# Kernel optimization log

Measured on AMD Instinct MI355X. Metric: run time of the kernel, lower is better.

The kernel has to match this reference:

```python
"""Hybrid parallel-head-group backbone for a flow-matching generator over latent tokens.

Two consecutive layers of one trunk. Each layer is a single adaLN-modulated mixer sub-layer whose
mixing width (= D_MODEL) is split into three head groups that read the same normalised input through
ONE combined input projection and write through ONE output projection:
  A: grouped-query attention, per-head RMS-normalised q/k, 2-D axial rotary (row/col of a GRID_W grid)
  B: short gated convolution  y = B * conv_w3(C * (W_in x)), centred depthwise width-3
  C: differential attention (two softmax maps, learned lambda, per-head sub-RMSNorm), 2-D axial rotary
Each branch is widened Mamba-style by a SiLU gate path of its own width.
Context tokens (CTX_LEN) are an un-noised prefix through the same weights, modulated by c_ctx, reading only
context; latent tokens attend in one softmax to all latent keys plus all context keys.

Inputs:  x (BATCH, SEQ, D_MODEL), c (BATCH, D_MODEL), ctx (BATCH, CTX_LEN, D_MODEL), c_ctx (D_MODEL,)
Output:  (BATCH, SEQ, D_MODEL) latent stream after the final RMSNorm.
"""
import math
import jax, jax.numpy as jnp
from jax import lax

D_MODEL = 4096
BATCH = 2
SEQ = 4096
DEPTH = 2

CTX_LEN = 256
GRID_W = 64
HEAD_DIM = 128
AXIS_DIM = HEAD_DIM // 2
ROPE_THETA = 10000.0
EPS = 1e-6
Q_BLOCK = 128
ATTN_SCALE = 1.0 / math.sqrt(HEAD_DIM)

A_WIDTH = D_MODEL // 2
A_HEADS = A_WIDTH // HEAD_DIM
A_KV_HEADS = A_HEADS // 4
A_GROUP = A_HEADS // A_KV_HEADS
B_WIDTH = D_MODEL // 4
CONV_K = 3
C_WIDTH = D_MODEL // 4
C_VDIM = 2 * HEAD_DIM
C_HEADS = C_WIDTH // C_VDIM
MIX_WIDTH = A_WIDTH + B_WIDTH + C_WIDTH

KA_COLS = A_KV_HEADS * HEAD_DIM
VA_COLS = A_KV_HEADS * HEAD_DIM
KC_COLS = C_HEADS * 2 * HEAD_DIM
VC_COLS = C_WIDTH
KV_COLS = KA_COLS + VA_COLS + KC_COLS + VC_COLS
QA_COLS = A_WIDTH
QC_COLS = C_HEADS * 2 * HEAD_DIM
REST_COLS = QA_COLS + QC_COLS + 3 * B_WIDTH + A_WIDTH + B_WIDTH + C_WIDTH
IN_COLS = KV_COLS + REST_COLS


def _split(u, sizes):
    idx, acc = [], 0
    for s in sizes[:-1]:
        acc += s
        idx.append(acc)
    return jnp.split(u, idx, axis=-1)


def _rms(x, g):
    xf = x.astype(jnp.float32)
    y = xf * lax.rsqrt(jnp.mean(xf * xf, axis=-1, keepdims=True) + EPS)
    return y.astype(x.dtype) * g


def _modulation(cvec, w_mod, b_mod):
    m = jax.nn.silu(cvec) @ w_mod + b_mod
    return jnp.split(m, 3, axis=-1)


def _axial_rope_tables(n):
    rows = n // GRID_W
    row = jnp.broadcast_to(jnp.arange(rows)[:, None], (rows, GRID_W)).reshape(-1)
    col = jnp.broadcast_to(jnp.arange(GRID_W)[None, :], (rows, GRID_W)).reshape(-1)
    inv = ROPE_THETA ** (-jnp.arange(0, AXIS_DIM, 2, dtype=jnp.float32) / AXIS_DIM)
    ar = row.astype(jnp.float32)[:, None] * inv
    ac = col.astype(jnp.float32)[:, None] * inv
    return (jnp.cos(ar), jnp.sin(ar), jnp.cos(ac), jnp.sin(ac))


def _rot(xp, cos, sin):
    x1, x2 = jnp.split(xp, 2, axis=-1)
    return jnp.concatenate([x1 * cos - x2 * sin, x2 * cos + x1 * sin], axis=-1)


def _apply_rope(x, tabs):
    shp = (x.shape[1],) + (1,) * (x.ndim - 3) + (AXIS_DIM // 2,)
    cr, sr, cc, sc = [t.reshape(shp).astype(x.dtype) for t in tabs]
    xr, xc = x[..., :AXIS_DIM], x[..., AXIS_DIM:]
    return jnp.concatenate([_rot(xr, cr, sr), _rot(xc, cc, sc)], axis=-1)


def _conv3(x, w):
    xp = jnp.pad(x, ((0, 0), (1, 1), (0, 0)))
    return xp[:, :-2] * w[0] + xp[:, 1:-1] * w[1] + xp[:, 2:] * w[2]


def _attend_gqa(q, k, v):
    s = jnp.einsum('bqkgd,bskd->bkgqs', q, k, preferred_element_type=jnp.float32) * ATTN_SCALE
    p = jax.nn.softmax(s, axis=-1).astype(v.dtype)
    return jnp.einsum('bkgqs,bskd->bqkgd', p, v)


def _attend_diff(q, k, v, lam):
    s = jnp.einsum('bqhcd,bshcd->bhcqs', q, k, preferred_element_type=jnp.float32) * ATTN_SCALE
    p = jax.nn.softmax(s, axis=-1)
    pd = (p[:, :, 0] - lam.astype(jnp.float32) * p[:, :, 1]).astype(v.dtype)
    return jnp.einsum('bhqs,bshe->bqhe', pd, v)


def _sweep_blocks(fn, q):
    b, s = q.shape[:2]
    nb = s // Q_BLOCK
    qb = jnp.moveaxis(q.reshape((b, nb, Q_BLOCK) + q.shape[2:]), 1, 0)
    ob = lax.map(fn, qb)
    return jnp.moveaxis(ob, 0, 1).reshape((b, s) + ob.shape[3:])


def _prep_kv(ukv, k_norm_a, tabs):
    b, t = ukv.shape[:2]
    ka, va, kc, vc = _split(ukv, [KA_COLS, VA_COLS, KC_COLS, VC_COLS])
    ka = _rms(ka.reshape(b, t, A_KV_HEADS, HEAD_DIM), k_norm_a)
    va = va.reshape(b, t, A_KV_HEADS, HEAD_DIM)
    kc = kc.reshape(b, t, C_HEADS, 2, HEAD_DIM)
    vc = vc.reshape(b, t, C_HEADS, C_VDIM)
    if tabs is not None:
        ka = _apply_rope(ka, tabs)
        kc = _apply_rope(kc, tabs)
    return ka, va, kc, vc


def _mix(urest, ka, va, kc, vc, q_norm_a, conv_w, lam, subln_g, lambda_init, w_out, tabs):
    b, t = urest.shape[:2]
    qa, qc, xb, bb, cb, za, zb, zc = _split(
        urest, [QA_COLS, QC_COLS, B_WIDTH, B_WIDTH, B_WIDTH, A_WIDTH, B_WIDTH, C_WIDTH])
    qa = _rms(qa.reshape(b, t, A_KV_HEADS, A_GROUP, HEAD_DIM), q_norm_a)
    qc = qc.reshape(b, t, C_HEADS, 2, HEAD_DIM)
    fa = lambda qblk: _attend_gqa(qblk, ka, va)
    fc = lambda qblk: _attend_diff(qblk, kc, vc, lam)
    if tabs is not None:
        qa = _apply_rope(qa, tabs)
        qc = _apply_rope(qc, tabs)
        oa = _sweep_blocks(fa, qa)
        oc = _sweep_blocks(fc, qc)
    else:
        oa = fa(qa)
        oc = fc(qc)
    oa = oa.reshape(b, t, A_WIDTH) * jax.nn.silu(za)
    yb = bb * _conv3(cb * xb, conv_w) * jax.nn.silu(zb)
    oc = (_rms(oc, subln_g) * (1.0 - lambda_init)).reshape(b, t, C_WIDTH) * jax.nn.silu(zc)
    return jnp.concatenate([oa, yb, oc], axis=-1) @ w_out


def setup_inputs(seed: int = 0) -> dict:
    key = jax.random.key(seed)
    ks = jax.random.split(key, 20)
    f32 = jnp.float32
    nrm = lambda k, shp: jax.random.normal(k, shp, f32)
    return {
        "x": nrm(ks[0], (BATCH, SEQ, D_MODEL)),
        "c": nrm(ks[1], (BATCH, D_MODEL)),
        "ctx": nrm(ks[2], (BATCH, CTX_LEN, D_MODEL)),
        "c_ctx": nrm(ks[3], (D_MODEL,)),
        "w_mod": nrm(ks[4], (DEPTH, D_MODEL, 3 * D_MODEL)) * (0.5 * D_MODEL ** -0.5),
        "b_mod": nrm(ks[5], (DEPTH, 3 * D_MODEL)) * 0.01,
        "norm_g": 1.0 + 0.02 * nrm(ks[6], (DEPTH, D_MODEL)),
        "w_in": nrm(ks[7], (DEPTH, D_MODEL, IN_COLS)) * D_MODEL ** -0.5,
        "q_norm_a": 1.0 + 0.02 * nrm(ks[8], (DEPTH, HEAD_DIM)),
        "k_norm_a": 1.0 + 0.02 * nrm(ks[9], (DEPTH, HEAD_DIM)),
        "conv_w": nrm(ks[10], (DEPTH, CONV_K, B_WIDTH)) * CONV_K ** -0.5,
        "lambda_q1": 0.1 * nrm(ks[11], (DEPTH, HEAD_DIM)),
        "lambda_k1": 0.1 * nrm(ks[12], (DEPTH, HEAD_DIM)),
        "lambda_q2": 0.1 * nrm(ks[13], (DEPTH, HEAD_DIM)),
        "lambda_k2": 0.1 * nrm(ks[14], (DEPTH, HEAD_DIM)),
        "subln_g": 1.0 + 0.02 * nrm(ks[15], (DEPTH, C_VDIM)),
        "w_out": nrm(ks[16], (DEPTH, MIX_WIDTH, D_MODEL)) * MIX_WIDTH ** -0.5,
        "final_g": 1.0 + 0.02 * nrm(ks[17], (D_MODEL,)),
    }


def reference(x, c, ctx, c_ctx, w_mod, b_mod, norm_g, w_in, q_norm_a, k_norm_a, conv_w,
              lambda_q1, lambda_k1, lambda_q2, lambda_k2, subln_g, w_out, final_g):
    tabs = _axial_rope_tables(x.shape[1])
    h, hc = x, ctx
    for i in range(DEPTH):
        update_ctx = i < DEPTH - 1
        lambda_init = 0.8 - 0.6 * math.exp(-0.3 * i)
        lam = (jnp.exp(jnp.sum(lambda_q1[i] * lambda_k1[i])) -
               jnp.exp(jnp.sum(lambda_q2[i] * lambda_k2[i])) + lambda_init)
        shift, scale, gate = [m[:, None, :] for m in _modulation(c, w_mod[i], b_mod[i])]
        cshift, cscale, cgate = _modulation(c_ctx, w_mod[i], b_mod[i])
        n = _rms(h, norm_g[i]) * (1.0 + scale) + shift
        nc = _rms(hc, norm_g[i]) * (1.0 + cscale) + cshift
        u = n @ w_in[i]
        uc = nc @ (w_in[i] if update_ctx else w_in[i][:, :KV_COLS])
        kvl = _prep_kv(u[..., :KV_COLS], k_norm_a[i], tabs)
        kvc = _prep_kv(uc[..., :KV_COLS], k_norm_a[i], None)
        ka, va, kc, vc = [jnp.concatenate([a, b_], axis=1) for a, b_ in zip(kvc, kvl)]
        out = _mix(u[..., KV_COLS:], ka, va, kc, vc, q_norm_a[i], conv_w[i], lam, subln_g[i],
                   lambda_init, w_out[i], tabs)
        if update_ctx:
            out_c = _mix(uc[..., KV_COLS:], *kvc, q_norm_a[i], conv_w[i], lam, subln_g[i],
                         lambda_init, w_out[i], None)
            hc = hc + cgate * out_c
        h = h + gate * out
    return _rms(h, final_g)
```

## Files before the change

### kernel.hip

```cpp
#include <hip/hip_runtime.h>
#include <hip/hip_bf16.h>
#include <cstdio>
#include <cstdint>

#ifndef MK_REP
#define MK_REP 0
#endif
#ifndef MK_AVAR
#define MK_AVAR 0
#endif
#ifndef MK_PER_PHASE
#define MK_PER_PHASE 0
#endif

__device__ __forceinline__ int hw_lane() { int l; asm volatile("v_mbcnt_lo_u32_b32 %0, -1, 0\n\tv_mbcnt_hi_u32_b32 %0, -1, %0" : "=&v"(l)); return l; }
namespace pg8 {
#define PG8_LAS __attribute__((address_space(3)))
typedef unsigned short bf16_t;
typedef short bf16x8 __attribute__((ext_vector_type(8)));
typedef float f32x4 __attribute__((ext_vector_type(4)));
typedef unsigned u32x4 __attribute__((ext_vector_type(4)));
constexpr int BM = 256, BK = 64, HALF = 128, HTB = HALF * BK * 2, STAGE_BYTES = 8 * HTB, NXCD = 8, WGM = 8;

__host__ __device__ __forceinline__ int lds_byte(int r, int c) { const int st = (r >> 4) * 2 + (c >> 5), rr = r & 15, cc = c & 31, ob = rr * 64 + cc * 2; return st * 1024 + (ob ^ (((ob >> 9) & 1) << 5)); }
// ... 295 lines not shown
}
__device__ __forceinline__ void pv_d0(f32x16* o, int vb, bf16x8 pa0, bf16x8 pa1, bf16x8 pa2, bf16x8 pa3) {
  pv_one<0>(o[0], vb, pa0, pa1, pa2, pa3); pv_one<1>(o[1], vb, pa0, pa1, pa2, pa3); pv_one<2>(o[2], vb, pa0, pa1, pa2, pa3); pv_one<3>(o[3], vb, pa0, pa1, pa2, pa3);
}

__device__ __forceinline__ float shx(float v, int mask, int lane) { return __int_as_float(__builtin_amdgcn_ds_bpermute((lane ^ mask) << 2, __float_as_int(v))); }
typedef int v8i32 __attribute__((ext_vector_type(8)));
constexpr float QS8 = 0.088388347648318440f * 1.4426950408889634f * 128.f;
template <bool F8OUT = false>
__device__ __forceinline__ void q_prep(bf16x8 (&qr)[8], const float* __restrict__ gn, const float* __restrict__ rope, int t, int hi, int lane, v8i32* q8 = nullptr) {
  float x[8][8];
#pragma unroll
  for (int d0 = 0; d0 < 8; ++d0) { const u32x4 w = *reinterpret_cast<const u32x4*>(&qr[d0]);
    x[d0][0] = __uint_as_float(w.x << 16); x[d0][1] = __uint_as_float(w.x & 0xffff0000u); x[d0][2] = __uint_as_float(w.y << 16); x[d0][3] = __uint_as_float(w.y & 0xffff0000u);
    x[d0][4] = __uint_as_float(w.z << 16); x[d0][5] = __uint_as_float(w.z & 0xffff0000u); x[d0][6] = __uint_as_float(w.w << 16); x[d0][7] = __uint_as_float(w.w & 0xffff0000u); }
  if (gn) {
    float ss = 0.f;
#pragma unroll
    for (int d0 = 0; d0 < 8; ++d0)
#pragma unroll
      for (int i = 0; i < 8; ++i) ss += x[d0][i] * x[d0][i];
    ss += shx(ss, 32, lane);
    const float rstd = 1.f / sqrtf(ss * (1.f / 128.f) + 1e-6f);
#pragma unroll
    for (int d0 = 0; d0 < 8; ++d0) { const float4 g0 = *(const float4*)(gn + d0 * 16 + hi * 8), g1 = *(const float4*)(gn + d0 * 16 + hi * 8 + 4);
      x[d0][0] *= rstd * g0.x; x[d0][1] *= rstd * g0.y; x[d0][2] *= rstd * g0.z; x[d0][3] *= rstd * g0.w; x[d0][4] *= rstd * g1.x; x[d0][5] *= rstd * g1.y; x[d0][6] *= rstd * g1.z; x[d0][7] *= rstd * g1.w; }
  }
  if (rope) {
#pragma unroll
    for (int hf = 0; hf < 2; ++hf) { const int pos = hf ? (t & 63) : (t >> 6);
#pragma unroll
      for (int q1 = 0; q1 < 2; ++q1) { const int jx = q1 * 16 + hi * 8;
        const float4 c0 = *(const float4*)(rope + pos * 32 + jx), c1 = *(const float4*)(rope + pos * 32 + jx + 4), s0 = *(const float4*)(rope + 2048 + pos * 32 + jx), s1 = *(const float4*)(rope + 2048 + pos * 32 + jx + 4);
        const float cs[8] = {c0.x, c0.y, c0.z, c0.w, c1.x, c1.y, c1.z, c1.w}, sn[8] = {s0.x, s0.y, s0.z, s0.w, s1.x, s1.y, s1.z, s1.w};
        const int da = hf * 4 + q1, db = da + 2;
#pragma unroll
        for (int i = 0; i < 8; ++i) { const float a = x[da][i], b = x[db][i]; x[da][i] = a * cs[i] - b * sn[i]; x[db][i] = b * cs[i] + a * sn[i]; } } }
  }
#pragma unroll
  for (int d0 = 0; d0 < 8; ++d0) { u32x4 w = {cvtpk(x[d0][0], x[d0][1]), cvtpk(x[d0][2], x[d0][3]), cvtpk(x[d0][4], x[d0][5]), cvtpk(x[d0][6], x[d0][7])}; qr[d0] = *reinterpret_cast<bf16x8*>(&w); }
  if constexpr (F8OUT) {
#pragma unroll
    for (int ds = 0; ds < 2; ++ds)
#pragma unroll
      for (int w = 0; w < 8; ++w) { const int d0 = ds * 4 + (w >> 1), i = (w & 1) * 4; unsigned r = 0u;
        r = __builtin_amdgcn_cvt_pk_fp8_f32(x[d0][i] * QS8, x[d0][i + 1] * QS8, r, false); r = __builtin_amdgcn_cvt_pk_fp8_f32(x[d0][i + 2] * QS8, x[d0][i + 3] * QS8, r, true); q8[ds][w] = (int)r; }
  }
}

typedef __attribute__((address_space(3))) unsigned char lds_u8;
__device__ __forceinline__ void glds16(const void* gsrc, unsigned lds_dst) { unsigned keep;
  asm volatile("s_mov_b32 %0, m0\n\ts_mov_b32 m0, %2\n\ts_nop 0\n\tglobal_load_lds_dwordx4 %1, off\n\ts_mov_b32 m0, %0" : "=&s"(keep) : "v"(gsrc), "s"(lds_dst) : "memory"); }
__device__ __forceinline__ void qkt_l(f32x16& p0, f32x16& p1, const lds_u8* Ks, const bf16x8* qr, int r32, int hi) {
  p0 = f32x16{}; p1 = f32x16{};
#pragma unroll
  for (int d0 = 0; d0 < 8; ++d0) { const int cb = (d0 * 16 + hi * 8) * 2;
    const bf16x8 b0 = *(const __attribute__((address_space(3))) bf16x8*)(Ks + KSWZ(r32, cb));
    const bf16x8 b1 = *(const __attribute__((address_space(3))) bf16x8*)(Ks + KSWZ(32 + r32, cb));
    p0 = __builtin_amdgcn_mfma_f32_32x32x16_bf16(b0, qr[d0], p0, 0, 0, 0);
    p1 = __builtin_amdgcn_mfma_f32_32x32x16_bf16(b1, qr[d0], p1, 0, 0, 0); }
}
template <int VW> constexpr int v_rd_off2(int d0, int ks, int half) { return d0 * 512 + ks * (4096 * VW) + half * (2048 * VW); }
template <int VW, int D0> __device__ __forceinline__ void pv_one2(f32x16& od, int vb, bf16x8 pa0, bf16x8 pa1, bf16x8 pa2, bf16x8 pa3) {
  const s16x4 l0 = tr_read<v_rd_off2<VW>(D0, 0, 0)>(vb), h0 = tr_read<v_rd_off2<VW>(D0, 0, 1)>(vb), l1 = tr_read<v_rd_off2<VW>(D0, 1, 0)>(vb), h1 = tr_read<v_rd_off2<VW>(D0, 1, 1)>(vb);
  const s16x4 l2 = tr_read<v_rd_off2<VW>(D0, 2, 0)>(vb), h2 = tr_read<v_rd_off2<VW>(D0, 2, 1)>(vb), l3 = tr_read<v_rd_off2<VW>(D0, 3, 0)>(vb), h3 = tr_read<v_rd_off2<VW>(D0, 3, 1)>(vb);
  asm volatile("s_waitcnt lgkmcnt(0)" ::: "memory"); SBAR();
#define PK(L, H) (bf16x8){L[0], L[1], L[2], L[3], H[0], H[1], H[2], H[3]}
  od = __builtin_amdgcn_mfma_f32_32x32x16_bf16(pa0, PK(l0, h0), od, 0, 0, 0);
  od = __builtin_amdgcn_mfma_f32_32x32x16_bf16(pa1, PK(l1, h1), od, 0, 0, 0);
  od = __builtin_amdgcn_mfma_f32_32x32x16_bf16(pa2, PK(l2, h2), od, 0, 0, 0);
  od = __builtin_amdgcn_mfma_f32_32x32x16_bf16(pa3, PK(l3, h3), od, 0, 0, 0);
#undef PK
}
template <int VW> __device__ __forceinline__ void pv_all2(f32x16* o, int vb, bf16x8 pa0, bf16x8 pa1, bf16x8 pa2, bf16x8 pa3) {
  pv_one2<VW, 0>(o[0], vb, pa0, pa1, pa2, pa3); pv_one2<VW, 1>(o[1], vb, pa0, pa1, pa2, pa3); pv_one2<VW, 2>(o[2], vb, pa0, pa1, pa2, pa3); pv_one2<VW, 3>(o[3], vb, pa0, pa1, pa2, pa3);
  if constexpr (VW == 2) { pv_one2<VW, 4>(o[4], vb, pa0, pa1, pa2, pa3); pv_one2<VW, 5>(o[5], vb, pa0, pa1, pa2, pa3); pv_one2<VW, 6>(o[6], vb, pa0, pa1, pa2, pa3); pv_one2<VW, 7>(o[7], vb, pa0, pa1, pa2, pa3); }
}
template <int VW> constexpr int dma_slot_bytes() { return 16384 + 16384 * VW; }
template <int VW> constexpr int dma_lds_bytes() { return 2 * dma_slot_bytes<VW>() + NW * 64 * 4; }
template <int VW, int LDQ, int LDK, int LDV, int LDO, int LDZ, bool GATED, int VAR = 0>
__device__ __forceinline__ void attn_dma_body(const bf16* __restrict__ Qb, const bf16* __restrict__ Kh, const bf16* __restrict__ Vh, unsigned short* __restrict__ Ob, const unsigned short* __restrict__ Zb, int seq, lds_u8* lds,
                                              const float* __restrict__ qgain, const float* __restrict__ qrope, int qt0, int wv) {
  constexpr int SLOT = dma_slot_bytes<VW>(), NVI = 2 * VW, NOPS = 2 + NVI;
  int tid = wv * 64 + hw_lane(); asm volatile("" : "+v"(tid));
  const int wid = __builtin_amdgcn_readfirstlane(tid >> 6), lane = tid & 63, r32 = lane & 31, hi = lane >> 5;
  const unsigned lbase = (unsigned)(size_t)lds;
  __attribute__((address_space(3))) float* ws = (__attribute__((address_space(3))) float*)(lds + 2 * SLOT) + wid * 64;
  __attribute__((address_space(3))) float* li_l = ws; __attribute__((address_space(3))) float* al_l = ws + 32;
  float m_reg = -1e30f, l_reg = 0; f32x16 o[4 * VW]; bf16x8 qr[8];
#pragma unroll
  for (int d = 0; d < 4 * VW; ++d) o[d] = f32x16{};
  unsigned koff[2], voff[NVI];
#pragma unroll
  for (int i = 0; i < 2; ++i) { const int ch = i * 512 + tid, row = ch >> 4, sc = ch & 15, c = sc ^ (row & 7); koff[i] = (unsigned)(row * LDK + c * 8); }
#pragma unroll
  for (int i = 0; i < NVI; ++i) { const int ch = i * 512 + tid, st = ch >> 5, kk7 = (ch >> 2) & 7, c8 = ch & 3, kg = st / (4 * VW), cblk = st % (4 * VW), kk = kg * 8 + kk7;
    const int k = (kk & ~0xC) | ((kk & 4) << 1) | ((kk & 8) >> 1); voff[i] = (unsigned)(k * LDV + cblk * 32 + c8 * 8); }
  const unsigned ldsw = lbase + (unsigned)wid * 1024u;
#define ISSUE(slot, k0) do { _Pragma("unroll") for (int _i = 0; _i < 2; ++_i) glds16(Kh + (size_t)(k0) * LDK + koff[_i], (unsigned)__builtin_amdgcn_readfirstlane(ldsw + (slot) * SLOT + _i * 8192)); \
    _Pragma("unroll") for (int _i = 0; _i < NVI; ++_i) glds16(Vh + (size_t)(k0) * LDV + voff[_i], (unsigned)__builtin_amdgcn_readfirstlane(ldsw + (slot) * SLOT + 16384 + _i * 8192)); } while (0)
#define WAITBAR(N) asm volatile("s_waitcnt vmcnt(" #N ") lgkmcnt(0)\n\ts_barrier" ::: "memory")
#define LBAR() asm volatile("s_waitcnt lgkmcnt(0)\n\ts_barrier" ::: "memory")
#define RESC(a) do { if (__any((a) < 1.f)) { if (hi == 0) al_l[r32] = (a); asm volatile("s_waitcnt lgkmcnt(0)" ::: "memory"); \
    _Pragma("unroll") for (int d = 0; d < 4 * VW; ++d) _Pragma("unroll") for (int r = 0; r < 16; ++r) o[d][r] *= al_l[crow(r, hi)]; } } while (0)
#define TILE(slot) do { if constexpr (VAR != 4) qkt_l(p0, p1, lds + (slot) * SLOT, qr, r32, hi); else { asm volatile("" : "+v"(p0), "+v"(p1)); } \
    if constexpr (VAR != 1) { partialSM(p0, p1, m_reg, mn, al); RESC(al); finishSM(p0, p1, al, l_reg, pa0, pa1, pa2, pa3); } \
    else { u32x4 w0 = {cvtpk(p0[0], p0[1]), cvtpk(p0[2], p0[3]), cvtpk(p0[4], p0[5]), cvtpk(p0[6], p0[7])}, w1 = {cvtpk(p0[8], p0[9]), cvtpk(p0[10], p0[11]), cvtpk(p0[12], p0[13]), cvtpk(p0[14], p0[15])}, \
           w2 = {cvtpk(p1[0], p1[1]), cvtpk(p1[2], p1[3]), cvtpk(p1[4], p1[5]), cvtpk(p1[6], p1[7])}, w3 = {cvtpk(p1[8], p1[9]), cvtpk(p1[10], p1[11]), cvtpk(p1[12], p1[13]), cvtpk(p1[14], p1[15])}; \
           pa0 = *reinterpret_cast<bf16x8*>(&w0); pa1 = *reinterpret_cast<bf16x8*>(&w1); pa2 = *reinterpret_cast<bf16x8*>(&w2); pa3 = *reinterpret_cast<bf16x8*>(&w3); l_reg = 1.f; } \
    SBAR(); \
    if constexpr (VAR != 2) pv_all2<VW>(o, vb0 + (slot) * SLOT, pa0, pa1, pa2, pa3); else { asm volatile("" :: "v"(pa0), "v"(pa1), "v"(pa2), "v"(pa3)); } } while (0)
  const int NT = seq / KVBLK;
  ISSUE(0, 0); ISSUE(1, KVBLK);
  const bf16* Qw = Qb + (long)(wid * QBLK + r32) * LDQ + hi * 8;
#pragma unroll
  for (int d0 = 0; d0 < 8; ++d0) qr[d0] = ld8(Qw + d0 * 16);
  q_prep(qr, qgain, qrope, qt0 + wid * QBLK + r32, hi, lane);
#pragma unroll
  for (int d0 = 0; d0 < 8; ++d0) asm volatile("" :: "v"(qr[d0]));
  const int vb0 = (int)lbase + 16384 + v_rd_base(lane);
  f32x16 p0 = {}, p1 = {}; float mn, al; bf16x8 pa0, pa1, pa2, pa3;
  for (int j = 0; j < NT; j += 2) {
    if constexpr (NOPS == 4) WAITBAR(4); else WAITBAR(6);
    TILE(0);
    LBAR();
    if (j + 2 < NT) { if constexpr (VAR != 3) ISSUE(0, (j + 2) * KVBLK); if constexpr (NOPS == 4) WAITBAR(4); else WAITBAR(6); } else WAITBAR(0);
    TILE(1);
    LBAR();
    if constexpr (VAR != 3) { if (j + 3 < NT) ISSUE(1, (j + 3) * KVBLK); }
  }
  if (hi == 0) li_l[r32] = l_reg; asm volatile("s_waitcnt lgkmcnt(0)" ::: "memory");
  float rli[16];
#pragma unroll
  for (int r = 0; r < 16; ++r) rli[r] = __builtin_amdgcn_rcpf(li_l[crow(r, hi)]);
  const bool odd = (r32 & 1) != 0; const int cpair = r32 & ~1;
  unsigned short* Ow = Ob + (long)(wid * QBLK) * LDO; const unsigned short* Zw = Zb + (long)(wid * QBLK) * LDZ;
#pragma unroll
  for (int r = 0; r < 16; r += 2) { const int orow = crow(odd ? r + 1 : r, hi);
#pragma unroll
    for (int d0 = 0; d0 < 4 * VW; ++d0) { const float a = o[d0][r] * rli[r], b = o[d0][r + 1] * rli[r + 1];
      const float recv = shx(odd ? a : b, 1, lane);
      float lo = odd ? recv : a, hi2 = odd ? b : recv;
      const long off = (long)orow * LDO + d0 * 32 + cpair;
      if constexpr (GATED) { const unsigned z = *(const unsigned*)(Zw + (long)orow * LDZ + d0 * 32 + cpair); const float z0 = __uint_as_float(z << 16), z1 = __uint_as_float(z & 0xffff0000u);
        lo *= z0 / (1.f + __expf(-z0)); hi2 *= z1 / (1.f + __expf(-z1)); }
      *(unsigned*)(Ow + off) = cvtpk(lo, hi2); } }
#undef ISSUE
#undef WAITBAR
#undef LBAR
#undef RESC
#undef TILE
}
template <int VW> constexpr int f8_slot_bytes() { return 8192 + 8192 * VW; }
template <int VW> constexpr int f8_lds_bytes() { return (VW == 1 ? 4 : 2) * f8_slot_bytes<VW>() + NW * 64 * 4 + 2048; }
template <int VW, int LDQ, int LDO, int LDZ, bool GATED>
__device__ __forceinline__ void attn_fp8_body(const bf16* __restrict__ Qb, const unsigned char* __restrict__ K8, const unsigned char* __restrict__ V8, unsigned short* __restrict__ Ob,
                                              const unsigned short* __restrict__ Zb, int seq, lds_u8* lds, const float* __restrict__ qgain, const float* __restrict__ qrope, int qt0, int wv) {
  constexpr int SLOT = f8_slot_bytes<VW>();
  constexpr float THR8 = 4.f;
  constexpr float THRL = 2.f + THR8 * 1.4426950408889634f;
  int tid = wv * 64 + hw_lane(); asm volatile("" : "+v"(tid));
  const int wid = __builtin_amdgcn_readfirstlane(tid >> 6), lane = tid & 63, r32 = lane & 31, hi = lane >> 5;
  const unsigned lbase = (unsigned)(size_t)lds;
  __attribute__((address_space(3))) float* ws = (__attribute__((address_space(3))) float*)(lds + (VW == 1 ? 4 : 2) * SLOT) + wid * 64;
  __attribute__((address_space(3))) float* li_l = ws; __attribute__((address_space(3))) float* al_l = ws + 32;
  float l_reg = 0; f32x16 o[4 * VW]; bf16x8 qr[8]; v8i32 q8[2];
  const unsigned ksrc = (unsigned)((tid >> 3) * 128 + (((tid & 7) ^ (((tid >> 3) >> 1) & 7)) << 4));
  const unsigned vsrc = (unsigned)((tid >> 2) * 64 + (((tid & 3) ^ (((tid >> 2) >> 2) & 3)) << 4));
  const unsigned ldsw = lbase + (unsigned)wid * 1024u;
#define ISSUE(slot, j) do { glds16(K8 + (size_t)(j) * 8192 + ksrc, (unsigned)__builtin_amdgcn_readfirstlane(ldsw + (slot) * SLOT)); \
    _Pragma("unroll") for (int _i = 0; _i < VW; ++_i) glds16(V8 + (size_t)(j) * (8192 * VW) + _i * 8192 + vsrc, (unsigned)__builtin_amdgcn_readfirstlane(ldsw + (slot) * SLOT + 8192 + _i * 8192)); } while (0)
#define WAITBAR(N) asm volatile("s_waitcnt vmcnt(" #N ") lgkmcnt(0)\n\ts_barrier" ::: "memory")
#define LBAR() asm volatile("s_waitcnt lgkmcnt(0)\n\ts_barrier" ::: "memory")
#define RESC(a) do { if (__any((a) < 1.f)) { if (hi == 0) al_l[r32] = (a); asm volatile("s_waitcnt lgkmcnt(0)" ::: "memory"); \
    _Pragma("unroll") for (int d = 0; d < 4 * VW; ++d) _Pragma("unroll") for (int r = 0; r < 16; ++r) o[d][r] *= al_l[crow(r, hi)]; \
    { _Pragma("unroll") for (int r = 0; r < 16; ++r) ls[r] *= al_l[crow(r, hi)]; } } } while (0)
  typedef __attribute__((address_space(3))) u32x4 lds_u32x4;
  const int fk = (r32 >> 1) & 7, gv = (r32 >> 2) & 3;
  const lds_u8* kA00 = lds + r32 * 128 + (((0 + hi * 2 + 0) ^ fk) << 4); const lds_u8* kA01 = lds + r32 * 128 + (((0 + hi * 2 + 1) ^ fk) << 4);
  const lds_u8* kA10 = lds + r32 * 128 + (((4 + hi * 2 + 0) ^ fk) << 4); const lds_u8* kA11 = lds + r32 * 128 + (((4 + hi * 2 + 1) ^ fk) << 4);
  const lds_u8* vA0 = lds + r32 * 64 + (((hi * 2 + 0) ^ gv) << 4); const lds_u8* vA1 = lds + r32 * 64 + (((hi * 2 + 1) ^ gv) << 4);
#define KFRAG(dst, slot, blk, ds) do { const u32x4 _a = *(const lds_u32x4*)(((ds) ? kA10 : kA00) + (slot) * SLOT + (blk) * 4096), _b = *(const lds_u32x4*)(((ds) ? kA11 : kA01) + (slot) * SLOT + (blk) * 4096); \
    dst = (v8i32){(int)_a.x, (int)_a.y, (int)_a.z, (int)_a.w, (int)_b.x, (int)_b.y, (int)_b.z, (int)_b.w}; } while (0)
#define VFRAG(dst, slot, cb) do { const u32x4 _a = *(const lds_u32x4*)(vA0 + (slot) * SLOT + 8192 + (cb) * 2048), _b = *(const lds_u32x4*)(vA1 + (slot) * SLOT + 8192 + (cb) * 2048); \
    dst = (v8i32){(int)_a.x, (int)_a.y, (int)_a.z, (int)_a.w, (int)_b.x, (int)_b.y, (int)_b.z, (int)_b.w}; } while (0)
#define MM8(A, B, C) __builtin_amdgcn_mfma_scale_f32_32x32x64_f8f6f4(A, B, C, 0, 0, 0, 0x7f7f7f7f, 0, 0x7f7f7f7f)
#define MMQ(A, B, C) __builtin_amdgcn_mfma_scale_f32_32x32x64_f8f6f4(A, B, C, 0, 0, 0, 0x7f7f7f7f, 0, 0x74747474)
  const unsigned kb00 = (unsigned)(size_t)kA00, kb01 = (unsigned)(size_t)kA01, kb10 = (unsigned)(size_t)kA10, kb11 = (unsigned)(size_t)kA11, vb0_ = (unsigned)(size_t)vA0, vb1_ = (unsigned)(size_t)vA1;
#define DSR(dst, base, off) asm volatile("ds_read_b128 %0, %1 offset:%2" : "=&v"(dst) : "v"(base), "i"(off) : "memory")
#define LW_(N, A, B) do { asm volatile("s_waitcnt lgkmcnt(" #N ")" : "+v"(A), "+v"(B) :: "memory"); SBAR(); } while (0)
#define F8(A, B) ((v8i32){(int)A.x, (int)A.y, (int)A.z, (int)A.w, (int)B.x, (int)B.y, (int)B.z, (int)B.w})
#define QK2(slot) do { u32x4 a0, b0, a1, b1; \
    DSR(a0, kb00, (slot) * SLOT); DSR(b0, kb01, (slot) * SLOT); DSR(a1, kb00, (slot) * SLOT + 4096); DSR(b1, kb01, (slot) * SLOT + 4096); \
    LW_(2, a0, b0); p0 = MMQ(F8(a0, b0), q8[0], cin); asm volatile("" : "+v"(p0)); LW_(0, a1, b1); p1 = MMQ(F8(a1, b1), q8[0], cin); asm volatile("" : "+v"(p1)); SBAR(); \
    DSR(a0, kb10, (slot) * SLOT); DSR(b0, kb11, (slot) * SLOT); DSR(a1, kb10, (slot) * SLOT + 4096); DSR(b1, kb11, (slot) * SLOT + 4096); \
    LW_(2, a0, b0); p0 = MMQ(F8(a0, b0), q8[1], p0); asm volatile("" : "+v"(p0)); LW_(0, a1, b1); p1 = MMQ(F8(a1, b1), q8[1], p1); asm volatile("" : "+v"(p1)); SBAR(); } while (0)
#define VRD(a, b, slot, cb) do { DSR(a, vb0_, (slot) * SLOT + 8192 + (cb) * 2048); DSR(b, vb1_, (slot) * SLOT + 8192 + (cb) * 2048); } while (0)
#define PIN(x) asm volatile("" : "+v"(x))
#define PV2(slot) do { u32x4 xa, xb, ya, yb; VRD(xa, xb, slot, 0); \
    VRD(ya, yb, slot, 1); LW_(2, xa, xb); o[0] = MM8(pf, F8(xa, xb), o[0]); PIN(o[0]); VRD(xa, xb, slot, 2); LW_(2, ya, yb); o[1] = MM8(pf, F8(ya, yb), o[1]); PIN(o[1]); \
    VRD(ya, yb, slot, 3); LW_(2, xa, xb); o[2] = MM8(pf, F8(xa, xb), o[2]); PIN(o[2]); VRD(xa, xb, slot, 4); LW_(2, ya, yb); o[3] = MM8(pf, F8(ya, yb), o[3]); PIN(o[3]); \
    VRD(ya, yb, slot, 5); LW_(2, xa, xb); o[4] = MM8(pf, F8(xa, xb), o[4]); PIN(o[4]); VRD(xa, xb, slot, 6); LW_(2, ya, yb); o[5] = MM8(pf, F8(ya, yb), o[5]); PIN(o[5]); \
    VRD(ya, yb, slot, 7); LW_(2, xa, xb); o[6] = MM8(pf, F8(xa, xb), o[6]); PIN(o[6]); DSR(xa, onesb, 0); DSR(xb, onesb, 1024); LW_(2, ya, yb); o[7] = MM8(pf, F8(ya, yb), o[7]); PIN(o[7]); \
    LW_(0, xa, xb); ls = MM8(pf, F8(xa, xb), ls); PIN(ls); SBAR(); } while (0)
#define TILE(slot, first) do { \
      \
    if constexpr (VW == 1) { v8i32 ka, kb, kc, kd; KFRAG(ka, slot, 0, 0); KFRAG(kb, slot, 1, 0); KFRAG(kc, slot, 0, 1); KFRAG(kd, slot, 1, 1); \
      p0 = MMQ(ka, q8[0], cin); p1 = MMQ(kb, q8[0], cin); p0 = MMQ(kc, q8[1], p0); p1 = MMQ(kd, q8[1], p1); } \
    else { QK2(slot); } \
      \
    { float pmax = p0[0]; _Pragma("unroll") for (int r = 1; r < 16; ++r) pmax = fmaxf(pmax, p0[r]); _Pragma("unroll") for (int r = 0; r < 16; ++r) pmax = fmaxf(pmax, p1[r]); \
      { auto rr = __builtin_amdgcn_permlane32_swap(__float_as_uint(pmax), __float_as_uint(pmax), false, false); pmax = fmaxf(__uint_as_float(rr[0]), __uint_as_float(rr[1])); } \
      if (__builtin_expect(!(first) && __all(pmax <= THRL), 1)) { al = 1.f; } \
      else { const float dm = (first) ? pmax - 2.f : fmaxf(pmax - 2.f, 0.f); al = (first) ? 1.f : __builtin_amdgcn_exp2f(-dm); \
        _Pragma("unroll") for (int r = 0; r < 16; ++r) { p0[r] -= dm; p1[r] -= dm; cin[r] -= dm; } } } \
      \
    v8i32 pf; { float ps = 0.f; \
      _Pragma("unroll") for (int w = 0; w < 4; ++w) { const float e0 = __builtin_amdgcn_exp2f(p0[4 * w]), e1 = __builtin_amdgcn_exp2f(p0[4 * w + 1]), e2 = __builtin_amdgcn_exp2f(p0[4 * w + 2]), e3 = __builtin_amdgcn_exp2f(p0[4 * w + 3]); \
        unsigned r_ = 0u; r_ = __builtin_amdgcn_cvt_pk_fp8_f32(e0, e1, r_, false); r_ = __builtin_amdgcn_cvt_pk_fp8_f32(e2, e3, r_, true); asm volatile("" : "+v"(r_)); pf[w] = (int)r_; SBAR(); } \
      _Pragma("unroll") for (int w = 0; w < 4; ++w) { const float e0 = __builtin_amdgcn_exp2f(p1[4 * w]), e1 = __builtin_amdgcn_exp2f(p1[4 * w + 1]), e2 = __builtin_amdgcn_exp2f(p1[4 * w + 2]), e3 = __builtin_amdgcn_exp2f(p1[4 * w + 3]); \
        unsigned r_ = 0u; r_ = __builtin_amdgcn_cvt_pk_fp8_f32(e0, e1, r_, false); r_ = __builtin_amdgcn_cvt_pk_fp8_f32(e2, e3, r_, true); asm volatile("" : "+v"(r_)); pf[4 + w] = (int)r_; SBAR(); } \
      } \
    SBAR(); RESC(al); SBAR();     \
    if constexpr (VW == 1) { _Pragma("unroll") for (int cb = 0; cb < 4; cb += 2) { v8i32 va, vb; VFRAG(va, slot, cb); VFRAG(vb, slot, cb + 1); o[cb] = MM8(pf, va, o[cb]); o[cb + 1] = MM8(pf, vb, o[cb + 1]); } \
      ls = MM8(pf, ones8, ls); }     \
    else { PV2(slot); } } while (0)
  const int NT = seq / KVBLK;
  ISSUE(0, 0); ISSUE(1, 1);
  const bf16* Qw = Qb + (long)(wid * QBLK + r32) * LDQ + hi * 8;
#pragma unroll
  for (int d0 = 0; d0 < 8; ++d0) qr[d0] = ld8(Qw + d0 * 16);
  q_prep<true>(qr, qgain, qrope, qt0 + wid * QBLK + r32, hi, lane, q8);
  asm volatile("" :: "v"(q8[0]), "v"(q8[1]));
#pragma unroll
  for (int d = 0; d < 4 * VW; ++d) o[d] = f32x16{};
  f32x16 p0, p1, cin, ls = f32x16{}; float al; v8i32 ones8;
  if constexpr (VW == 1) { int one = 0x38383838; asm volatile("" : "+v"(one)); _Pragma("unroll") for (int w = 0; w < 8; ++w) ones8[w] = one; }
  else { ((__attribute__((address_space(3))) unsigned*)(lds + 2 * SLOT + NW * 256))[tid] = 0x38383838u; }
  const unsigned onesb = lbase + 2 * SLOT + NW * 256 + (unsigned)lane * 16u;
#pragma unroll
  for (int r = 0; r < 16; ++r) { float two = 2.f; asm volatile("" : "+v"(two)); cin[r] = two; }
  const bool odd = (r32 & 1) != 0; const int cpair = r32 & ~1;
  unsigned short* Ow = Ob + (long)(wid * QBLK) * LDO; const unsigned short* Zw = Zb + (long)(wid * QBLK) * LDZ;
  unsigned zr[GATED ? 8 : 1][GATED ? 4 * VW : 1];
#define ZPREF() do { if constexpr (GATED) { _Pragma("unroll") for (int r = 0; r < 8; ++r) { const int orow = crow(odd ? 2 * r + 1 : 2 * r, hi); \
      _Pragma("unroll") for (int d0 = 0; d0 < 4 * VW; ++d0) zr[r][d0] = *(const unsigned*)(Zw + (long)orow * LDZ + d0 * 32 + cpair); } } } while (0)
  if (wid >= 4) __builtin_amdgcn_s_setprio(1);
  if constexpr (VW == 1) {
    v8i32 pf, pfp; u32x4 vx[4], vy[4];
#define STEP(k) do { if ((k) + 1 < NT) WAITBAR(2); else WAITBAR(0); if ((k) + 2 < NT) ISSUE(((k) + 2) & 3, (k) + 2); } while (0)
#define QK1(sl) do { v8i32 ka, kb, kc, kd; KFRAG(ka, sl, 0, 0); KFRAG(kb, sl, 1, 0); KFRAG(kc, sl, 0, 1); KFRAG(kd, sl, 1, 1); \
      p0 = MMQ(ka, q8[0], cin); p1 = MMQ(kb, q8[0], cin); p0 = MMQ(kc, q8[1], p0); p1 = MMQ(kd, q8[1], p1); PIN(p0); PIN(p1); } while (0)
#define VREAD(sl) do { const unsigned v0_ = vb0_ + (unsigned)(sl) * SLOT, v1_ = vb1_ + (unsigned)(sl) * SLOT; \
      _Pragma("unroll") for (int cb = 0; cb < 4; ++cb) { DSR(vx[cb], v0_, 8192 + (cb) * 2048); DSR(vy[cb], v1_, 8192 + (cb) * 2048); } } while (0)
#define VWAIT() asm volatile("s_waitcnt lgkmcnt(0)" : "+v"(vx[0]), "+v"(vy[0]), "+v"(vx[1]), "+v"(vy[1]), "+v"(vx[2]), "+v"(vy[2]), "+v"(vx[3]), "+v"(vy[3]) :: "memory")
#define PVM(cb) do { o[cb] = MM8(pfp, F8(vx[cb], vy[cb]), o[cb]); PIN(o[cb]); SBAR(); } while (0)
#define EXPG(pp, w, dst) do { const float e0 = __builtin_amdgcn_exp2f(pp[4 * (w)]), e1 = __builtin_amdgcn_exp2f(pp[4 * (w) + 1]), e2 = __builtin_amdgcn_exp2f(pp[4 * (w) + 2]), e3 = __builtin_amdgcn_exp2f(pp[4 * (w) + 3]); \
      unsigned r_ = 0u; r_ = __builtin_amdgcn_cvt_pk_fp8_f32(e0, e1, r_, false); r_ = __builtin_amdgcn_cvt_pk_fp8_f32(e2, e3, r_, true); asm volatile("" : "+v"(r_)); pf[dst] = (int)r_; SBAR(); } while (0)
#define SMX(first, PVON) do { \
      { float pmax = p0[0]; _Pragma("unroll") for (int r = 1; r < 16; ++r) pmax = fmaxf(pmax, p0[r]); _Pragma("unroll") for (int r = 0; r < 16; ++r) pmax = fmaxf(pmax, p1[r]); \
        { auto rr = __builtin_amdgcn_permlane32_swap(__float_as_uint(pmax), __float_as_uint(pmax), false, false); pmax = fmaxf(__uint_as_float(rr[0]), __uint_as_float(rr[1])); } \
        if (__builtin_expect(!(first) && __all(pmax <= THRL), 1)) { al = 1.f; } \
        else { const float dm = (first) ? pmax - 2.f : fmaxf(pmax - 2.f, 0.f); al = (first) ? 1.f : __builtin_amdgcn_exp2f(-dm); \
          _Pragma("unroll") for (int r = 0; r < 16; ++r) { p0[r] -= dm; p1[r] -= dm; cin[r] -= dm; } } } \
      SBAR(); if (PVON) VWAIT(); \
      EXPG(p0, 0, 0); if (PVON) PVM(0); EXPG(p0, 1, 1); EXPG(p0, 2, 2); if (PVON) PVM(1); EXPG(p0, 3, 3); \
      EXPG(p1, 0, 4); if (PVON) PVM(2); EXPG(p1, 1, 5); EXPG(p1, 2, 6); if (PVON) PVM(3); EXPG(p1, 3, 7); \
      if (PVON) { ls = MM8(pfp, ones8, ls); PIN(ls); SBAR(); } \
      RESC(al); SBAR(); \
      _Pragma("unroll") for (int w = 0; w < 8; ++w) pfp[w] = pf[w]; } while (0)
    STEP(0); QK1(0); SMX(true, 0);
    for (int k = 1; k < NT; ++k) { STEP(k); QK1(k & 3); VREAD((k - 1) & 3); SMX(false, 1); }
    ZPREF();
    VREAD((NT - 1) & 3); VWAIT(); PVM(0); PVM(1); PVM(2); PVM(3); ls = MM8(pfp, ones8, ls);
#undef STEP
#undef QK1
#undef VREAD
#undef VWAIT
#undef PVM
#undef EXPG
#undef SMX
  } else {
  for (int j = 0; j + 2 < NT; j += 2) {
    WAITBAR(3);
    TILE(0, j == 0);
    LBAR();
    ISSUE(0, j + 2); WAITBAR(3);
    TILE(1, false);
    LBAR();
    ISSUE(1, j + 3);
  }
  WAITBAR(3);
  TILE(0, NT == 2);
  WAITBAR(0);
  ZPREF();
  TILE(1, false);
  }
#undef ZPREF
  __builtin_amdgcn_s_setprio(0);
  float rli[16];
  if constexpr (true) {
#pragma unroll
    for (int r = 0; r < 16; ++r) rli[r] = 0.0625f * __builtin_amdgcn_rcpf(ls[r]);
  } else {
    if (hi == 0) li_l[r32] = l_reg; asm volatile("s_waitcnt lgkmcnt(0)" ::: "memory");
#pragma unroll
    for (int r = 0; r < 16; ++r) rli[r] = 0.0625f * __builtin_amdgcn_rcpf(li_l[crow(r, hi)]);
  }
#pragma unroll
  for (int r = 0; r < 16; r += 2) { const int orow = crow(odd ? r + 1 : r, hi);
#pragma unroll
    for (int d0 = 0; d0 < 4 * VW; ++d0) { const float a = o[d0][r] * rli[r], b = o[d0][r + 1] * rli[r + 1];
      const float recv = shx(odd ? a : b, 1, lane);
      float lo = odd ? recv : a, hi2 = odd ? b : recv;
      if constexpr (GATED) { const unsigned z = zr[r >> 1][d0]; const float z0 = __uint_as_float(z << 16), z1 = __uint_as_float(z & 0xffff0000u);
        lo *= z0 * __builtin_amdgcn_rcpf(1.f + __expf(-z0)); hi2 *= z1 * __builtin_amdgcn_rcpf(1.f + __expf(-z1)); }
      *(unsigned*)(Ow + (long)orow * LDO + d0 * 32 + cpair) = cvtpk(lo, hi2); }
    if constexpr (VW == 2) SBAR(); }
#undef ISSUE
#undef WAITBAR
#undef LBAR
#undef RESC
#undef KFRAG
#undef VFRAG
#undef MM8
#undef MMQ
#undef DSR
#undef LW_
#undef F8
#undef QK2
#undef VRD
#undef PV2
#undef PIN
#undef TILE
}
}

constexpr int DM = 4096, NB = 2, SEQ = 4096, CTXL = 256, RB = SEQ + CTXL  , RT = NB * RB  ;
constexpr int INC = 13312, KVC = 3072, MIXW = 4096, OW = 6144;
constexpr int C_KA = 0, C_VA = 512, C_KC = 1024, C_VC = 2048, C_QA = 3072, C_QC = 5120, C_XB = 6144, C_BB = 7168, C_CB = 8192, C_ZA = 9216, C_ZB = 11264, C_ZC = 12288;
constexpr float EPS = 1e-6f;
constexpr int NPHASE = 14;

constexpr size_t MiB = 1u << 20;
constexpr size_t WS_CTL = 0, CTL_ZERO_BYTES = 1 * MiB;
constexpr size_t WS_ROPE = 1 * MiB;
constexpr size_t WS_WIN = 2 * MiB;
constexpr size_t WS_WOUT = 210 * MiB;
constexpr size_t WS_NB = 274 * MiB;
constexpr size_t WS_U = 342 * MiB;
constexpr size_t WS_O = 563 * MiB;
constexpr size_t WS_MIX = 767 * MiB;
constexpr size_t WS_H1 = 835 * MiB;
constexpr size_t WS_SLAB = 971 * MiB;
constexpr size_t WS_END = 1035 * MiB;
static_assert(WS_WIN + (size_t)2 * INC * DM * 2 <= WS_WOUT && WS_WOUT + (size_t)2 * DM * DM * 2 <= WS_NB && WS_NB + (size_t)RT * DM * 2 <= WS_U && WS_U + (size_t)RT * INC * 2 <= WS_O
              && WS_O + (size_t)RT * 2048 * 2 <= WS_MIX && WS_MIX + (size_t)RT * MIXW * 2 <= WS_H1 && WS_H1 + (size_t)RT * DM * 4 <= WS_SLAB && WS_SLAB + (size_t)8 * 512 * 4096 * 4 <= WS_END, "d_ws map");
constexpr int CW_TMO = 0, CW_CODE = 1;
constexpr int CW_BAR = 4096;
constexpr int CW_MOD = 16384;
static_assert((CW_MOD + 2 * 3 * 12288) * 4 <= (int)CTL_ZERO_BYTES, "CTL words inside the memset region");

constexpr int NWAVES = 8;
constexpr int RING_OFF = 0, RING_BYTES = 139264;
constexpr int LDSCTL_OFF = RING_BYTES, MISC_OFF = LDSCTL_OFF + 320;
constexpr int LDS_BYTES = 147456;
static_assert(MISC_OFF + 128 <= LDS_BYTES && pg8::STAGE_BYTES <= RING_BYTES && (int)att::SHM_ATTN <= RING_BYTES && att::dma_lds_bytes<2>() <= RING_BYTES && att::f8_lds_bytes<2>() <= RING_BYTES && WS_O + 198 * MiB <= WS_MIX, "LDS / fp8 workspace map");

#define GAS __attribute__((address_space(1)))
#define LAS __attribute__((address_space(3)))
typedef unsigned short bf16;
typedef unsigned v4u __attribute__((ext_vector_type(4)));
typedef unsigned v2u __attribute__((ext_vector_type(2)));
typedef float f32x4 __attribute__((ext_vector_type(4)));
typedef GAS unsigned gu32;
#define RLX_AGENT __ATOMIC_RELAXED, __HIP_MEMORY_SCOPE_AGENT
#define LDS_WAIT() asm volatile("s_waitcnt lgkmcnt(0)" ::: "memory")
#define VM_WAIT() asm volatile("s_waitcnt vmcnt(0)" ::: "memory")
__device__ __forceinline__ unsigned pk2(float lo, float hi) { return pg8::cvt_pk_bf16(lo, hi); }
__device__ __forceinline__ float bflo(unsigned w) { return __uint_as_float(w << 16); }
__device__ __forceinline__ float bfhi(unsigned w) { return __uint_as_float(w & 0xffff0000u); }
__device__ __forceinline__ float silu_f(float v) { return v / (1.f + __expf(-v)); }

#define XB_TMO      128
#define XB_XCNT(j)  (256  + 64 * (j))
#define XB_XSUB(j)  (1280 + 64 * (j))
#define XB_XGEN(j)  (2304 + 64 * (j))
#define XB_TOP      3328
#define XB_TOPGEN   3392
#define XCD_BAR_WORDS 3456
#define XB_SPIN_CAP (1u << 18)
__device__ __forceinline__ unsigned xb_ld(unsigned* p)              { return __hip_atomic_load(p, __ATOMIC_RELAXED, __HIP_MEMORY_SCOPE_AGENT); }
__device__ __forceinline__ unsigned xb_add(unsigned* p, unsigned v) { return __hip_atomic_fetch_add(p, v, __ATOMIC_RELAXED, __HIP_MEMORY_SCOPE_AGENT); }
__device__ __forceinline__ unsigned xb_xcc_id() { return (unsigned)__builtin_amdgcn_s_getreg((3 << 11) | 20) & 0xFu; }
#define XB_SPIN(cond, bar) do { unsigned _sp = 0; while (cond) { __builtin_amdgcn_s_sleep(1); \
    if ((++_sp & 255u) == 0u) { if (xb_ld(&(bar)[XB_TMO])) break; if (_sp > XB_SPIN_CAP) { atomicAdd(&(bar)[XB_TMO], 1u); break; } } } } while (0)
struct XcdBarrier { unsigned* bar; unsigned x; volatile LAS unsigned* st; int wv; };
__device__ __forceinline__ XcdBarrier xcd_barrier_post(unsigned* bar, volatile LAS unsigned* st, int wv) {
    XcdBarrier b; b.bar = bar; b.x = xb_xcc_id(); b.st = st; b.wv = wv;
    if (wv == 0 && hw_lane() == 0) (void)xb_add(&bar[XB_XCNT(b.x)], 1u);
    return b;
}
__device__ __forceinline__ void xcd_barrier_complete(unsigned* bar, unsigned x, unsigned& nloc, unsigned& nx) {
    const unsigned G = gridDim.x * gridDim.y * gridDim.z;
    unsigned sum, cnt, mine, sp = 0u;
    for (;;) {
        sum = 0u; cnt = 0u; mine = 0u;
#pragma unroll
        for (unsigned j = 0; j < 16; ++j) { const unsigned c = xb_ld(&bar[XB_XCNT(j)]); sum += c; cnt += (c > 0u) ? 1u : 0u; mine = (j == x) ? c : mine; }
        if (sum == G) break;
        __builtin_amdgcn_s_sleep(1);
        if ((++sp & 255u) == 0u) { if (xb_ld(&bar[XB_TMO])) break; if (sp > XB_SPIN_CAP) { atomicAdd(&bar[XB_TMO], 1u); break; } }
    }
    nloc = mine > 0u ? mine : 1u; nx = cnt > 0u ? cnt : 1u;
}
__device__ __forceinline__ void xcd_barrier(const XcdBarrier& b) {
    asm volatile("s_waitcnt vmcnt(0)" ::: "memory");
    __syncthreads();
    if (b.wv == 0 && hw_lane() == 0) {
        unsigned* bar = b.bar;
        __builtin_amdgcn_s_waitcnt(0);
        unsigned nloc = b.st[0], nx = b.st[1];
        if (nloc == 0u) { xcd_barrier_complete(bar, b.x, nloc, nx); b.st[0] = nloc; b.st[1] = nx; }
        const unsigned old = xb_add(&bar[XB_XSUB(b.x)], 1u);
        const unsigned gen = old / nloc;
        if (old + 1u == (gen + 1u) * nloc) {
            __builtin_amdgcn_fence(__ATOMIC_RELEASE, "agent");
            asm volatile("s_waitcnt vmcnt(0)" ::: "memory");
            const unsigned og = xb_add(&bar[XB_TOP], 1u);
            const unsigned tg = og / nx;
            if (og + 1u == (tg + 1u) * nx) xb_add(&bar[XB_TOPGEN], 1u);
            else XB_SPIN(xb_ld(&bar[XB_TOPGEN]) == tg, bar);
            __builtin_amdgcn_fence(__ATOMIC_ACQUIRE, "agent");
            xb_add(&bar[XB_XGEN(b.x)], 1u);
            asm volatile("s_waitcnt vmcnt(0)" ::: "memory");
        } else {
            XB_SPIN(xb_ld(&bar[XB_XGEN(b.x)]) == gen, bar);
            __builtin_amdgcn_fence(__ATOMIC_ACQUIRE, "agent");
            asm volatile("s_waitcnt vmcnt(0)" ::: "memory");
        }
    }
    __syncthreads();
}

__device__ __forceinline__ int launder(int v) { asm volatile("" : "+v"(v)); return v; }
__device__ __forceinline__ float wave_sum(float v, int lane) {
#pragma unroll
    for (int o = 1; o < 64; o <<= 1) v += att::shx(v, o, lane);
    return v;
}

struct Args { const float* in[18]; float* out; unsigned char* ws; int ph_lo, ph_hi; };

struct TItem { const float* src; bf16* dst; int N; unsigned char* dst8; };
__device__ __forceinline__ TItem t_locate(int it, const float* w_in, const float* w_out, bf16* WIN_T, bf16* WOUT_T, unsigned char* W8) {
    constexpr int I_IN = (DM / 64) * (INC / 64), I_OUT = (DM / 64) * (DM / 64);
    TItem t; int r = it;
    if (r < 2 * I_IN) { const int l = r / I_IN; r -= l * I_IN; const int kb = r / (INC / 64), nb = r - kb * (INC / 64);
        t.src = w_in + (size_t)l * DM * INC + (size_t)(64 * kb) * INC + 64 * nb; t.dst = WIN_T + (size_t)l * INC * DM + (size_t)(64 * nb) * DM + 64 * kb; t.N = INC;
        const int tile = nb >> 2; t.dst8 = pg8::f8_tile(tile) ? W8 + ((size_t)l * (pg8::F8N * 256) + (size_t)pg8::f8_tile_index(tile) * 256 + (nb & 3) * 64) * 4096 + 64 * kb : nullptr; }
    else { r -= 2 * I_IN; const int l = r / I_OUT; r -= l * I_OUT; const int kb = r / (DM / 64), nb = r - kb * (DM / 64);
        t.src = w_out + (size_t)l * DM * DM + (size_t)(64 * kb) * DM + 64 * nb; t.dst = WOUT_T + (size_t)l * DM * DM + (size_t)(64 * nb) * DM + 64 * kb; t.N = DM; t.dst8 = nullptr; }
    return t;
}
__device__ __forceinline__ void t_load(f32x4 (&w)[16], const TItem& t, int lane) {
#pragma unroll
    for (int i = 0; i < 16; ++i) w[i] = __builtin_nontemporal_load((const f32x4*)(t.src + (size_t)(4 * i + (lane >> 4)) * t.N + 4 * (lane & 15)));
}
__device__ __forceinline__ void t_store(const f32x4 (&w)[16], bf16* dst, LAS float* scr, int lane, unsigned char* dst8 = nullptr) {
#pragma unroll
    for (int i = 0; i < 16; ++i) { const int kk = 4 * i + (lane >> 4); LAS float* d = scr + kk * 65 + 4 * (lane & 15); d[0] = w[i].x; d[1] = w[i].y; d[2] = w[i].z; d[3] = w[i].w; }
// ... 409 lines not shown
```

Baseline: 2.772 ms.

## Unify fp8 attention on 2-slot pipeline and stage output stores through LDS

Removes the specialised VW==1 four-slot software-pipelined loop with interleaved exp/PV and routes VW==1 through the generic two-slot TILE loop with adjusted wait counts, halving its LDS footprint. The epilogue now writes normalised, optionally gated outputs into a per-wave LDS staging area and then emits coalesced 16-byte global stores instead of scattered 4-byte stores. This trades the hand-tuned overlap of softmax and PV for lower LDS use, possibly higher occupancy, and better store coalescing.

```diff
diff --git a/kernel.hip b/kernel.hip
--- a/kernel.hip
+++ b/kernel.hip
@@ -471,7 +471,7 @@
 #undef TILE
 }
 template <int VW> constexpr int f8_slot_bytes() { return 8192 + 8192 * VW; }
-template <int VW> constexpr int f8_lds_bytes() { return (VW == 1 ? 4 : 2) * f8_slot_bytes<VW>() + NW * 64 * 4 + 2048; }
+template <int VW> constexpr int f8_lds_bytes() { return 2 * f8_slot_bytes<VW>() + NW * 64 * 4 + 2048; }
 template <int VW, int LDQ, int LDO, int LDZ, bool GATED>
 __device__ __forceinline__ void attn_fp8_body(const bf16* __restrict__ Qb, const unsigned char* __restrict__ K8, const unsigned char* __restrict__ V8, unsigned short* __restrict__ Ob,
                                               const unsigned short* __restrict__ Zb, int seq, lds_u8* lds, const float* __restrict__ qgain, const float* __restrict__ qrope, int qt0, int wv) {
@@ -481,7 +481,7 @@
   int tid = wv * 64 + hw_lane(); asm volatile("" : "+v"(tid));
   const int wid = __builtin_amdgcn_readfirstlane(tid >> 6), lane = tid & 63, r32 = lane & 31, hi = lane >> 5;
   const unsigned lbase = (unsigned)(size_t)lds;
-  __attribute__((address_space(3))) float* ws = (__attribute__((address_space(3))) float*)(lds + (VW == 1 ? 4 : 2) * SLOT) + wid * 64;
+  __attribute__((address_space(3))) float* ws = (__attribute__((address_space(3))) float*)(lds + 2 * SLOT) + wid * 64;
   __attribute__((address_space(3))) float* li_l = ws; __attribute__((address_space(3))) float* al_l = ws + 32;
   float l_reg = 0; f32x16 o[4 * VW]; bf16x8 qr[8]; v8i32 q8[2];
   const unsigned ksrc = (unsigned)((tid >> 3) * 128 + (((tid & 7) ^ (((tid >> 3) >> 1) & 7)) << 4));
@@ -559,63 +559,29 @@
   const unsigned onesb = lbase + 2 * SLOT + NW * 256 + (unsigned)lane * 16u;
 #pragma unroll
   for (int r = 0; r < 16; ++r) { float two = 2.f; asm volatile("" : "+v"(two)); cin[r] = two; }
-  const bool odd = (r32 & 1) != 0; const int cpair = r32 & ~1;
-  unsigned short* Ow = Ob + (long)(wid * QBLK) * LDO; const unsigned short* Zw = Zb + (long)(wid * QBLK) * LDZ;
-  unsigned zr[GATED ? 8 : 1][GATED ? 4 * VW : 1];
-#define ZPREF() do { if constexpr (GATED) { _Pragma("unroll") for (int r = 0; r < 8; ++r) { const int orow = crow(odd ? 2 * r + 1 : 2 * r, hi); \
-      _Pragma("unroll") for (int d0 = 0; d0 < 4 * VW; ++d0) zr[r][d0] = *(const unsigned*)(Zw + (long)orow * LDZ + d0 * 32 + cpair); } } } while (0)
   if (wid >= 4) __builtin_amdgcn_s_setprio(1);
-  if constexpr (VW == 1) {
-    v8i32 pf, pfp; u32x4 vx[4], vy[4];
-#define STEP(k) do { if ((k) + 1 < NT) WAITBAR(2); else WAITBAR(0); if ((k) + 2 < NT) ISSUE(((k) + 2) & 3, (k) + 2); } while (0)
-#define QK1(sl) do { v8i32 ka, kb, kc, kd; KFRAG(ka, sl, 0, 0); KFRAG(kb, sl, 1, 0); KFRAG(kc, sl, 0, 1); KFRAG(kd, sl, 1, 1); \
-      p0 = MMQ(ka, q8[0], cin); p1 = MMQ(kb, q8[0], cin); p0 = MMQ(kc, q8[1], p0); p1 = MMQ(kd, q8[1], p1); PIN(p0); PIN(p1); } while (0)
-#define VREAD(sl) do { const unsigned v0_ = vb0_ + (unsigned)(sl) * SLOT, v1_ = vb1_ + (unsigned)(sl) * SLOT; \
-      _Pragma("unroll") for (int cb = 0; cb < 4; ++cb) { DSR(vx[cb], v0_, 8192 + (cb) * 2048); DSR(vy[cb], v1_, 8192 + (cb) * 2048); } } while (0)
-#define VWAIT() asm volatile("s_waitcnt lgkmcnt(0)" : "+v"(vx[0]), "+v"(vy[0]), "+v"(vx[1]), "+v"(vy[1]), "+v"(vx[2]), "+v"(vy[2]), "+v"(vx[3]), "+v"(vy[3]) :: "memory")
-#define PVM(cb) do { o[cb] = MM8(pfp, F8(vx[cb], vy[cb]), o[cb]); PIN(o[cb]); SBAR(); } while (0)
-#define EXPG(pp, w, dst) do { const float e0 = __builtin_amdgcn_exp2f(pp[4 * (w)]), e1 = __builtin_amdgcn_exp2f(pp[4 * (w) + 1]), e2 = __builtin_amdgcn_exp2f(pp[4 * (w) + 2]), e3 = __builtin_amdgcn_exp2f(pp[4 * (w) + 3]); \
-      unsigned r_ = 0u; r_ = __builtin_amdgcn_cvt_pk_fp8_f32(e0, e1, r_, false); r_ = __builtin_amdgcn_cvt_pk_fp8_f32(e2, e3, r_, true); asm volatile("" : "+v"(r_)); pf[dst] = (int)r_; SBAR(); } while (0)
-#define SMX(first, PVON) do { \
-      { float pmax = p0[0]; _Pragma("unroll") for (int r = 1; r < 16; ++r) pmax = fmaxf(pmax, p0[r]); _Pragma("unroll") for (int r = 0; r < 16; ++r) pmax = fmaxf(pmax, p1[r]); \
-        { auto rr = __builtin_amdgcn_permlane32_swap(__float_as_uint(pmax), __float_as_uint(pmax), false, false); pmax = fmaxf(__uint_as_float(rr[0]), __uint_as_float(rr[1])); } \
-        if (__builtin_expect(!(first) && __all(pmax <= THRL), 1)) { al = 1.f; } \
-        else { const float dm = (first) ? pmax - 2.f : fmaxf(pmax - 2.f, 0.f); al = (first) ? 1.f : __builtin_amdgcn_exp2f(-dm); \
-          _Pragma("unroll") for (int r = 0; r < 16; ++r) { p0[r] -= dm; p1[r] -= dm; cin[r] -= dm; } } } \
-      SBAR(); if (PVON) VWAIT(); \
-      EXPG(p0, 0, 0); if (PVON) PVM(0); EXPG(p0, 1, 1); EXPG(p0, 2, 2); if (PVON) PVM(1); EXPG(p0, 3, 3); \
-      EXPG(p1, 0, 4); if (PVON) PVM(2); EXPG(p1, 1, 5); EXPG(p1, 2, 6); if (PVON) PVM(3); EXPG(p1, 3, 7); \
-      if (PVON) { ls = MM8(pfp, ones8, ls); PIN(ls); SBAR(); } \
-      RESC(al); SBAR(); \
-      _Pragma("unroll") for (int w = 0; w < 8; ++w) pfp[w] = pf[w]; } while (0)
-    STEP(0); QK1(0); SMX(true, 0);
-    for (int k = 1; k < NT; ++k) { STEP(k); QK1(k & 3); VREAD((k - 1) & 3); SMX(false, 1); }
-    ZPREF();
-    VREAD((NT - 1) & 3); VWAIT(); PVM(0); PVM(1); PVM(2); PVM(3); ls = MM8(pfp, ones8, ls);
-#undef STEP
-#undef QK1
-#undef VREAD
-#undef VWAIT
-#undef PVM
-#undef EXPG
-#undef SMX
-  } else {
   for (int j = 0; j + 2 < NT; j += 2) {
-    WAITBAR(3);
+    if constexpr (VW == 1) WAITBAR(2); else WAITBAR(3);
     TILE(0, j == 0);
     LBAR();
-    ISSUE(0, j + 2); WAITBAR(3);
+    ISSUE(0, j + 2); if constexpr (VW == 1) WAITBAR(2); else WAITBAR(3);
     TILE(1, false);
     LBAR();
     ISSUE(1, j + 3);
   }
-  WAITBAR(3);
+  if constexpr (VW == 1) WAITBAR(2); else WAITBAR(3);
   TILE(0, NT == 2);
   WAITBAR(0);
-  ZPREF();
+  const bool odd = (r32 & 1) != 0; const int cpair = r32 & ~1;
+  unsigned short* Ow = Ob + (long)(wid * QBLK) * LDO; const unsigned short* Zw = Zb + (long)(wid * QBLK) * LDZ;
+  unsigned zr[GATED ? 8 : 1][GATED ? 4 * VW : 1];
+  if constexpr (GATED) {
+#pragma unroll
+    for (int r = 0; r < 8; ++r) { const int orow = crow(odd ? 2 * r + 1 : 2 * r, hi);
+#pragma unroll
+      for (int d0 = 0; d0 < 4 * VW; ++d0) zr[r][d0] = *(const unsigned*)(Zw + (long)orow * LDZ + d0 * 32 + cpair); }
+  }
   TILE(1, false);
-  }
-#undef ZPREF
   __builtin_amdgcn_s_setprio(0);
   float rli[16];
   if constexpr (true) {
@@ -626,16 +592,27 @@
 #pragma unroll
     for (int r = 0; r < 16; ++r) rli[r] = 0.0625f * __builtin_amdgcn_rcpf(li_l[crow(r, hi)]);
   }
-#pragma unroll
-  for (int r = 0; r < 16; r += 2) { const int orow = crow(odd ? r + 1 : r, hi);
-#pragma unroll
-    for (int d0 = 0; d0 < 4 * VW; ++d0) { const float a = o[d0][r] * rli[r], b = o[d0][r + 1] * rli[r + 1];
-      const float recv = shx(odd ? a : b, 1, lane);
-      float lo = odd ? recv : a, hi2 = odd ? b : recv;
-      if constexpr (GATED) { const unsigned z = zr[r >> 1][d0]; const float z0 = __uint_as_float(z << 16), z1 = __uint_as_float(z & 0xffff0000u);
-        lo *= z0 * __builtin_amdgcn_rcpf(1.f + __expf(-z0)); hi2 *= z1 * __builtin_amdgcn_rcpf(1.f + __expf(-z1)); }
-      *(unsigned*)(Ow + (long)orow * LDO + d0 * 32 + cpair) = cvtpk(lo, hi2); }
-    if constexpr (VW == 2) SBAR(); }
+  LBAR();
+  lds_u8* stg = lds + wid * (32 * 272);
+#pragma unroll
+  for (int hv = 0; hv < VW; ++hv) {
+#pragma unroll
+    for (int r = 0; r < 16; r += 2) { const int orow = crow(odd ? r + 1 : r, hi);
+#pragma unroll
+      for (int dq = 0; dq < 4; ++dq) { const int d0 = hv * 4 + dq; const float a = o[d0][r] * rli[r], b = o[d0][r + 1] * rli[r + 1];
+        const float recv = shx(odd ? a : b, 1, lane);
+        float lo = odd ? recv : a, hi2 = odd ? b : recv;
+        if constexpr (GATED) { const unsigned z = zr[r >> 1][d0]; const float z0 = __uint_as_float(z << 16), z1 = __uint_as_float(z & 0xffff0000u);
+          lo *= z0 * __builtin_amdgcn_rcpf(1.f + __expf(-z0)); hi2 *= z1 * __builtin_amdgcn_rcpf(1.f + __expf(-z1)); }
+        *(__attribute__((address_space(3))) unsigned*)(stg + orow * 272 + (dq * 32 + cpair) * 2) = cvtpk(lo, hi2); }
+      if constexpr (VW == 2) SBAR(); }
+    asm volatile("s_waitcnt lgkmcnt(0)" ::: "memory");
+#pragma unroll
+    for (int c8 = 0; c8 < 8; ++c8) { const int ch = c8 * 64 + lane, row = ch >> 4, c16 = ch & 15;
+      const u32x4 w = *(const __attribute__((address_space(3))) u32x4*)(stg + row * 272 + c16 * 16);
+      *(u32x4*)(Ow + (long)row * LDO + hv * 128 + c16 * 8) = w; }
+    if constexpr (VW == 2) asm volatile("s_waitcnt lgkmcnt(0)" ::: "memory");
+  }
 #undef ISSUE
 #undef WAITBAR
 #undef LBAR
```

New measurement: 2.775 ms, median of 3. Within noise of the previous version (+0.1%).
